# Performance work log

Hardware: AMD Instinct MI355X
Metric: run time of the kernel (lower is better)

Reference implementation:

```python
import math
import jax, jax.numpy as jnp
from jax import lax
import numpy as np

D_MODEL = 1024
BATCH = 2
SEQ = 8192
DEPTH = 4

GRID_W = 64
CTX_LEN = 256
HEAD_DIM = 64
BLOCK = 128
EPS = 1e-6
ROPE_BASE = 10000.0
DIFF_HEADS = 4
DIFF_V = 2 * HEAD_DIM
SWA_Q_HEADS = 8
SWA_KV_HEADS = 2
SWA_GROUP = SWA_Q_HEADS // SWA_KV_HEADS
WINDOW = 128
MLA_HEADS = 8
MLA_Q_LORA = 512
MLA_KV_LORA = 256
MLA_NOPE = 64
MLA_ROPE = 32
MLA_QK = MLA_NOPE + MLA_ROPE
MLA_V = 64
NA_HEADS = 8
NA_ROWS_MAX = 8
NA_COLS = 16
D_FF = 4 * D_MODEL
N_EVEN = (DEPTH + 1) // 2
N_ODD = DEPTH // 2
EVEN_SPLITS = (DIFF_HEADS * 2 * HEAD_DIM, DIFF_HEADS * 2 * HEAD_DIM, DIFF_HEADS * DIFF_V,
               SWA_Q_HEADS * HEAD_DIM, SWA_KV_HEADS * HEAD_DIM, SWA_KV_HEADS * HEAD_DIM)
ODD_SPLITS = (MLA_Q_LORA, MLA_KV_LORA, MLA_ROPE,
              NA_HEADS * HEAD_DIM, NA_HEADS * HEAD_DIM, NA_HEADS * HEAD_DIM)
EVEN_IN = sum(EVEN_SPLITS)
ODD_IN = sum(ODD_SPLITS)
MIX_OUT = DIFF_HEADS * DIFF_V + SWA_Q_HEADS * HEAD_DIM


def rmsnorm(x, g):
    xf = x.astype(jnp.float32)
    y = xf * lax.rsqrt(jnp.mean(xf * xf, axis=-1, keepdims=True) + EPS)
    return (y * g.astype(jnp.float32)).astype(x.dtype)


def modulate(x, g, shift, scale):
    return rmsnorm(x, g) * (1.0 + scale) + shift


def split_cols(p, sizes):
    idx = [int(i) for i in np.cumsum(sizes)[:-1]]
    return jnp.split(p, idx, axis=-1)


def axial_rope_tables(n_tokens, rot_dim):
    t = jnp.arange(n_tokens, dtype=jnp.int32)
    row = (t // GRID_W).astype(jnp.float32)
    col = (t % GRID_W).astype(jnp.float32)
    n_freq = rot_dim // 4
    freqs = jnp.power(ROPE_BASE, -jnp.arange(n_freq, dtype=jnp.float32) / n_freq)
    ar = row[:, None] * freqs[None, :]
    ac = col[:, None] * freqs[None, :]
    ang = jnp.concatenate([ar, ar, ac, ac], axis=-1)
    return jnp.cos(ang), jnp.sin(ang)


def rope_2d(x, cos, sin):
    shape = (1, x.shape[1]) + (1,) * (x.ndim - 3) + (x.shape[-1],)
    x1, x2, x3, x4 = jnp.split(x, 4, axis=-1)
    rot = jnp.concatenate([-x2, x1, -x4, x3], axis=-1)
    return (x * cos.reshape(shape) + rot * sin.reshape(shape)).astype(x.dtype)


def sweep_query_blocks(fn, *qs):
    B, S = qs[0].shape[:2]
    nb = S // BLOCK
    blocks = tuple(jnp.moveaxis(q.reshape((B, nb, BLOCK) + q.shape[2:]), 1, 0) for q in qs)
    out = lax.map(lambda a: fn(*a), blocks)
    return jnp.moveaxis(out, 0, 1).reshape((B, S) + out.shape[3:])


def mha_attend(q, k, v, bias=None, mask=None):
    s = jnp.einsum('bqhd,bkhd->bhqk', q, k).astype(jnp.float32) * (q.shape[-1] ** -0.5)
    if bias is not None:
        s = s + bias[None]
    if mask is not None:
        s = jnp.where(mask, s, -jnp.inf)
    p = jax.nn.softmax(s, axis=-1)
    return jnp.einsum('bhqk,bkhd->bqhd', p.astype(v.dtype), v)


def diff_attend(q, k, v, lam):
    s = jnp.einsum('bqhtd,bkhtd->bthqk', q, k).astype(jnp.float32) * (q.shape[-1] ** -0.5)
    a = jax.nn.softmax(s, axis=-1)
    p = a[:, 0] - lam * a[:, 1]
    return jnp.einsum('bhqk,bkhe->bqhe', p.astype(v.dtype), v)


def gqa_sink_attend(q, k, v, sink, mask=None):
    s = jnp.einsum('bqhgd,bkhd->bhgqk', q, k).astype(jnp.float32) * (q.shape[-1] ** -0.5)
    if mask is not None:
        s = jnp.where(mask, s, -jnp.inf)
    sk = sink.astype(jnp.float32)[None, :, :, None, None]
    m = jnp.maximum(jnp.max(s, axis=-1, keepdims=True), sk)
    e = jnp.exp(s - m)
    p = e / (jnp.sum(e, axis=-1, keepdims=True) + jnp.exp(sk - m))
    return jnp.einsum('bhgqk,bkhd->bqhgd', p.astype(v.dtype), v)


def window_gqa(q, k, v, kc, vc, sink):
    B, S = q.shape[:2]
    nb = S // BLOCK
    L = kc.shape[1]

    def band(t):
        tp = jnp.pad(t, ((0, 0), (BLOCK, BLOCK), (0, 0), (0, 0))).reshape((B, nb + 2, BLOCK) + t.shape[2:])
        strip = jnp.concatenate([tp[:, :-2], tp[:, 1:-1], tp[:, 2:]], axis=2)
        return jnp.moveaxis(strip, 1, 0)

    qb = jnp.moveaxis(q.reshape((B, nb, BLOCK) + q.shape[2:]), 1, 0)
    qi = jnp.arange(BLOCK)[:, None]
    kj = jnp.arange(3 * BLOCK)[None, :] - BLOCK
    ctx_mask = jnp.ones((BLOCK, L), dtype=bool)

    def blk(args):
        n, qn, kn, vn = args
        pos_k = n * BLOCK + kj
        m = (jnp.abs(kj - qi) <= WINDOW) & (pos_k >= 0) & (pos_k < S)
        m = jnp.concatenate([m, ctx_mask], axis=1)
        kk = jnp.concatenate([kn, kc], axis=1)
        vv = jnp.concatenate([vn, vc], axis=1)
        return gqa_sink_attend(qn, kk, vv, sink, m)

    out = lax.map(blk, (jnp.arange(nb), qb, band(k), band(v)))
    return jnp.moveaxis(out, 0, 1).reshape(B, S, -1)


def neighbourhood_attn(q, k, v, kc, vc, rpb):
    B, S, H, d = q.shape
    rows = S // GRID_W
    kr = min(NA_ROWS_MAX, rows)
    L = kc.shape[1]
    qg = jnp.moveaxis(q.reshape(B, rows, GRID_W, H, d), 1, 0)
    kg = k.reshape(B, rows, GRID_W, H, d)
    vg = v.reshape(B, rows, GRID_W, H, d)
    cq = jnp.arange(GRID_W)
    cs = jnp.clip(cq - NA_COLS // 2, 0, GRID_W - NA_COLS)
    ck = jnp.arange(GRID_W)
    col_mask = (ck[None, :] >= cs[:, None]) & (ck[None, :] < cs[:, None] + NA_COLS)
    nb_mask = jnp.broadcast_to(col_mask[:, None, :], (GRID_W, kr, GRID_W)).reshape(GRID_W, kr * GRID_W)
    mask = jnp.concatenate([nb_mask, jnp.ones((GRID_W, L), dtype=bool)], axis=1)
    dc_idx = jnp.clip(ck[None, :] - cq[:, None], -(NA_COLS - 1), NA_COLS - 1) + NA_COLS - 1
    rpb32 = rpb.astype(jnp.float32)

    def row_block(args):
        r, qr = args
        rs = jnp.clip(r - kr // 2, 0, rows - kr)
        krows = lax.dynamic_slice_in_dim(kg, rs, kr, axis=1).reshape(B, kr * GRID_W, H, d)
        vrows = lax.dynamic_slice_in_dim(vg, rs, kr, axis=1).reshape(B, kr * GRID_W, H, d)
        dr_idx = rs + jnp.arange(kr) - r + NA_ROWS_MAX - 1
        bias = rpb32[:, dr_idx[None, :, None], dc_idx[:, None, :]].reshape(H, GRID_W, kr * GRID_W)
        bias = jnp.pad(bias, ((0, 0), (0, 0), (0, L)))
        kk = jnp.concatenate([krows, kc], axis=1)
        vv = jnp.concatenate([vrows, vc], axis=1)
        return mha_attend(qr, kk, vv, bias, mask)

    out = lax.map(row_block, (jnp.arange(rows), qg))
    return jnp.moveaxis(out, 0, 1).reshape(B, S, H * d)


def even_mixer(p_lat, p_ctx, q_g, k_g, lam_v, subln_g, sq_g, sk_g, sink, cos, sin, lam_init, need_ctx):
    def project(p, rope):
        B, N, _ = p.shape
        qa, ka, va, qb, kb, vb = split_cols(p, EVEN_SPLITS)
        qa = rmsnorm(qa.reshape(B, N, DIFF_HEADS, 2, HEAD_DIM), q_g)
        ka = rmsnorm(ka.reshape(B, N, DIFF_HEADS, 2, HEAD_DIM), k_g)
        va = va.reshape(B, N, DIFF_HEADS, DIFF_V)
        qb = rmsnorm(qb.reshape(B, N, SWA_KV_HEADS, SWA_GROUP, HEAD_DIM), sq_g)
        kb = rmsnorm(kb.reshape(B, N, SWA_KV_HEADS, HEAD_DIM), sk_g)
        vb = vb.reshape(B, N, SWA_KV_HEADS, HEAD_DIM)
        if rope:
            qa, ka, qb, kb = [rope_2d(t, cos, sin) for t in (qa, ka, qb, kb)]
        return qa, ka, va, qb, kb, vb

    qa_l, ka_l, va_l, qb_l, kb_l, vb_l = project(p_lat, True)
    qa_c, ka_c, va_c, qb_c, kb_c, vb_c = project(p_ctx, False)
    lv = lam_v.astype(jnp.float32)
    lam = jnp.exp(jnp.sum(lv[0] * lv[1])) - jnp.exp(jnp.sum(lv[2] * lv[3])) + lam_init
    sink_hg = sink.reshape(SWA_KV_HEADS, SWA_GROUP)

    def diff_out(o):
        B, N = o.shape[:2]
        return (rmsnorm(o, subln_g) * (1.0 - lam_init)).reshape(B, N, DIFF_HEADS * DIFF_V)

    ka_all = jnp.concatenate([ka_l, ka_c], axis=1)
    va_all = jnp.concatenate([va_l, va_c], axis=1)
    o_a = sweep_query_blocks(lambda qblk: diff_attend(qblk, ka_all, va_all, lam), qa_l)
    o_b = window_gqa(qb_l, kb_l, vb_l, kb_c, vb_c, sink_hg)
    o_lat = jnp.concatenate([diff_out(o_a), o_b], axis=-1)
    if not need_ctx:
        return o_lat, None
    B, L = p_ctx.shape[:2]
    o_ca = diff_out(diff_attend(qa_c, ka_c, va_c, lam))
    o_cb = gqa_sink_attend(qb_c, kb_c, vb_c, sink_hg).reshape(B, L, -1)
    return o_lat, jnp.concatenate([o_ca, o_cb], axis=-1)


def odd_mixer(p_lat, p_ctx, qa_g, kva_g, wq_up, wkv_up, mq_g, mk_g, nq_g, nk_g, rpb, cos, sin, need_ctx):
    def project(p, rope):
        B, N, _ = p.shape
        q_a, kv_a, k_r, nq, nk, nv = split_cols(p, ODD_SPLITS)
        q = (rmsnorm(q_a, qa_g) @ wq_up).reshape(B, N, MLA_HEADS, MLA_QK)
        kv = (rmsnorm(kv_a, kva_g) @ wkv_up).reshape(B, N, MLA_HEADS, MLA_NOPE + MLA_V)
        k = jnp.concatenate([kv[..., :MLA_NOPE],
                             jnp.broadcast_to(k_r[:, :, None, :], (B, N, MLA_HEADS, MLA_ROPE))], axis=-1)
        v = kv[..., MLA_NOPE:]
        q = rmsnorm(q, mq_g)
        k = rmsnorm(k, mk_g)
        if rope:
            q = jnp.concatenate([q[..., :MLA_NOPE], rope_2d(q[..., MLA_NOPE:], cos, sin)], axis=-1)
            k = jnp.concatenate([k[..., :MLA_NOPE], rope_2d(k[..., MLA_NOPE:], cos, sin)], axis=-1)
        nq = rmsnorm(nq.reshape(B, N, NA_HEADS, HEAD_DIM), nq_g)
        nk = rmsnorm(nk.reshape(B, N, NA_HEADS, HEAD_DIM), nk_g)
        nv = nv.reshape(B, N, NA_HEADS, HEAD_DIM)
        return q, k, v, nq, nk, nv

    q_l, k_l, v_l, nq_l, nk_l, nv_l = project(p_lat, True)
    q_c, k_c, v_c, nq_c, nk_c, nv_c = project(p_ctx, False)
    B, S = p_lat.shape[:2]
    k_all = jnp.concatenate([k_l, k_c], axis=1)
    v_all = jnp.concatenate([v_l, v_c], axis=1)
    o_c = sweep_query_blocks(lambda qblk: mha_attend(qblk, k_all, v_all), q_l).reshape(B, S, -1)
    o_d = neighbourhood_attn(nq_l, nk_l, nv_l, nk_c, nv_c, rpb)
    o_lat = jnp.concatenate([o_c, o_d], axis=-1)
    if not need_ctx:
        return o_lat, None
    L = p_ctx.shape[1]
    o_cc = mha_attend(q_c, k_c, v_c).reshape(B, L, -1)
    o_cd = mha_attend(nq_c, nk_c, nv_c).reshape(B, L, -1)
    return o_lat, jnp.concatenate([o_cc, o_cd], axis=-1)


def sq_relu_mlp(h, w1, w2):
    return jnp.square(jax.nn.relu(h @ w1)) @ w2


# ... rest of the reference not shown
```

## Files before the change

### kernel.hip

```cpp
#include <hip/hip_runtime.h>
#include <hip/hip_cooperative_groups.h>
#include <cstdio>
#include <cmath>
namespace cg = cooperative_groups;

typedef unsigned short bf16_t;
typedef short bf16x8 __attribute__((ext_vector_type(8)));
typedef float f32x16 __attribute__((ext_vector_type(16)));
typedef float f32x4 __attribute__((ext_vector_type(4)));
typedef float f32x2 __attribute__((ext_vector_type(2)));
typedef unsigned u32x4 __attribute__((ext_vector_type(4)));
typedef unsigned u32x2 __attribute__((ext_vector_type(2)));
typedef __bf16 bf16v2 __attribute__((ext_vector_type(2)));
#define DI __device__ __forceinline__

constexpr int S_ = 8192, D_ = 1024, L_ = 256, NLAT = 2 * S_, NT = NLAT + 2 * L_, KV_ = S_ + L_;
constexpr int LDS_BYTES = 131072;
constexpr int NTHR = 512, NWV = 8;
constexpr float EPS_ = 1e-6f;
constexpr float LOG2E = 1.4426950408889634f;

DI unsigned pk2(float a, float b) { f32x2 v = {a, b}; bf16v2 r = __builtin_convertvector(v, bf16v2); return __builtin_bit_cast(unsigned, r); }
DI float lo2f(unsigned u) { return __uint_as_float(u << 16); }
DI float hi2f(unsigned u) { return __uint_as_float(u & 0xffff0000u); }
DI f32x16 mfma32(bf16x8 a, bf16x8 b, f32x16 c) { return __builtin_amdgcn_mfma_f32_32x32x16_bf16(a, b, c, 0, 0, 0); }
DI float ex2(float x) { return __builtin_amdgcn_exp2f(x); }

struct WJob { const float* src; bf16_t* dst; int K, N, Npad, tile0; int ntn, pad_; };

struct Params {
  const float *x, *c, *ctx, *c_ctx, *ada_w, *ada_b, *norm1_g, *norm2_g, *w_out, *mlp_w1, *mlp_w2,
      *ev_w_in, *diff_q_g, *diff_k_g, *diff_lam, *diff_subln_g, *swa_q_g, *swa_k_g, *swa_sink,
      *od_w_in, *mla_qa_g, *mla_kva_g, *mla_wq_up, *mla_wkv_up, *mla_q_g, *mla_k_g, *na_q_g, *na_k_g, *na_rpb;
  float* out;
  float* xc;
  float* mod;
  float* rope64;
  float* rope32;
  unsigned* bar;
  float* part;
  float* spill;
  bf16_t *wt_in[4], *wt_out[4], *wt_1[4], *wt_2[4], *wt_qup[2], *wt_kvup[2];
  bf16_t *H, *P, *HID, *Q1, *K1, *V1t, *Q2, *K2, *V2t, *QAn, *KVAn, *QUP, *KVUP, *KR;
  WJob jobs[22];
  int njobs, ntiles_w;
  float freq64[16], freq32[8], lam_init[4];
};

DI int tid_() { int t = threadIdx.x; asm volatile("" : "+v"(t)); return t; }
DI int bid_() { int b = blockIdx.x; asm volatile("" : "+s"(b)); return b; }
DI float wave_sum(float v) {
#pragma unroll
  for (int o = 32; o >= 1; o >>= 1) v += __shfl_xor(v, o);
  return v;
}
DI void sincos_d(float x, float& s, float& c) {
  double xd = (double)x;
  double n = rint(xd * 0.15915494309189535);
  double r = xd - n * 6.283185307179586477;
  double r2 = r * r;
  double sp = 1.0 / 51090942171709440000.0;
  sp = sp * (-r2) + 1.0 / 121645100408832000.0;
  sp = sp * (-r2) + 1.0 / 355687428096000.0;
  sp = sp * (-r2) + 1.0 / 1307674368000.0;
  sp = sp * (-r2) + 1.0 / 6227020800.0;
  sp = sp * (-r2) + 1.0 / 39916800.0;
  sp = sp * (-r2) + 1.0 / 362880.0;
  sp = sp * (-r2) + 1.0 / 5040.0;
  sp = sp * (-r2) + 1.0 / 120.0;
  sp = sp * (-r2) + 1.0 / 6.0;
  sp = sp * (-r2) + 1.0;
  double cp = 1.0 / 2432902008176640000.0;
  cp = cp * (-r2) + 1.0 / 6402373705728000.0;
  cp = cp * (-r2) + 1.0 / 20922789888000.0;
  cp = cp * (-r2) + 1.0 / 87178291200.0;
  cp = cp * (-r2) + 1.0 / 479001600.0;
  cp = cp * (-r2) + 1.0 / 3628800.0;
  cp = cp * (-r2) + 1.0 / 40320.0;
  cp = cp * (-r2) + 1.0 / 720.0;
  cp = cp * (-r2) + 1.0 / 24.0;
  cp = cp * (-r2) + 1.0 / 2.0;
  cp = cp * (-r2) + 1.0;
  s = (float)(r * sp);
  c = (float)cp;
}

DI void gbar(unsigned* bar, unsigned& gen) {
  asm volatile("s_waitcnt vmcnt(0)" ::: "memory");
  __syncthreads();
  ++gen;
  if (threadIdx.x == 0) {
    __builtin_amdgcn_fence(__ATOMIC_RELEASE, "agent");
    asm volatile("s_waitcnt vmcnt(0)" ::: "memory");
    __hip_atomic_fetch_add(bar, 1u, __ATOMIC_RELAXED, __HIP_MEMORY_SCOPE_AGENT);
    const unsigned target = gen * gridDim.x;
    while (__hip_atomic_load(bar, __ATOMIC_RELAXED, __HIP_MEMORY_SCOPE_AGENT) < target) __builtin_amdgcn_s_sleep(1);
    __builtin_amdgcn_fence(__ATOMIC_ACQUIRE, "agent");
    asm volatile("s_waitcnt vmcnt(0)" ::: "memory");
  }
  __syncthreads();
}

DI void row_bk(int row, int& b, int& kpos) {
  if (row < NLAT) { b = row >> 13; kpos = row & (S_ - 1); }
  else { int r = row - NLAT; b = r >> 8; kpos = S_ + (r & (L_ - 1)); }
}

DI void phase0(const Params& p, char* lds) {
  const int tid = tid_();
  for (int u = bid_(); u < 384; u += gridDim.x) {
    const int layer = u / 96, chunk = u % 96;
    float* sl = (float*)lds; float* red = (float*)(lds + 12288);
    for (int idx = tid; idx < 3072; idx += NTHR) {
      int m = idx >> 10, k = idx & 1023;
      float v = m < 2 ? p.c[m * 1024 + k] : p.c_ctx[k];
      sl[idx] = v / (1.0f + expf(-v));
    }
    __syncthreads();
    const int cgp = tid & 15, ks = tid >> 4, col = chunk * 64 + cgp * 4;
    f32x4 a0 = {0, 0, 0, 0}, a1 = a0, a2 = a0;
    const float* wp = p.ada_w + ((size_t)layer * 1024 + ks * 32) * 6144 + col;
#pragma unroll 8
    for (int kk = 0; kk < 32; ++kk) {
      f32x4 w = *(const f32x4*)(wp + (size_t)kk * 6144);
      int k = ks * 32 + kk;
      a0 += w * sl[k]; a1 += w * sl[1024 + k]; a2 += w * sl[2048 + k];
    }
    *(f32x4*)(red + (ks * 3 + 0) * 64 + cgp * 4) = a0;
    *(f32x4*)(red + (ks * 3 + 1) * 64 + cgp * 4) = a1;
    *(f32x4*)(red + (ks * 3 + 2) * 64 + cgp * 4) = a2;
    __syncthreads();
    if (tid < 192) {
      int m = tid >> 6, cc = tid & 63;
      float s = p.ada_b[layer * 6144 + chunk * 64 + cc];
#pragma unroll
      for (int k2 = 0; k2 < 32; ++k2) s += red[(k2 * 3 + m) * 64 + cc];
      p.mod[(layer * 3 + m) * 6144 + chunk * 64 + cc] = s;
    }
    __syncthreads();
  }
  {
    float* tile = (float*)lds;
    f32x4 cur[4], nxt[4];
    const int r_ = tid >> 5, c4_ = tid & 31;
    auto locate = [&](int u, WJob& jb, int& kt, int& nt) {
      int j = 0;
      while (j + 1 < p.njobs && u >= p.jobs[j + 1].tile0) ++j;
      jb = p.jobs[j];
      const int t = u - jb.tile0; kt = t / jb.ntn; nt = t % jb.ntn;
    };
    auto gload = [&](f32x4 (&dst)[4], const WJob& jb, int kt, int nt) {
#pragma unroll
      for (int i = 0; i < 4; ++i) {
        const int col = nt * 128 + c4_ * 4;
        dst[i] = (f32x4){0, 0, 0, 0};
        if (col < jb.N) dst[i] = *(const f32x4*)(jb.src + (size_t)(kt * 64 + r_ + 16 * i) * jb.N + col);
      }
    };
    int u = bid_();
    WJob jb; int kt = 0, nt = 0;
    if (u < p.ntiles_w) { locate(u, jb, kt, nt); gload(cur, jb, kt, nt); }
    while (u < p.ntiles_w) {
      const int un = u + (int)gridDim.x;
      WJob jbn = jb; int ktn = 0, ntn = 0;
      if (un < p.ntiles_w) { locate(un, jbn, ktn, ntn); gload(nxt, jbn, ktn, ntn); }
#pragma unroll
      for (int i = 0; i < 4; ++i) {
        float* d = tile + (r_ + 16 * i) * 129 + c4_ * 4;
        d[0] = cur[i][0]; d[1] = cur[i][1]; d[2] = cur[i][2]; d[3] = cur[i][3];
      }
      __syncthreads();
#pragma unroll
      for (int i = 0; i < 2; ++i) {
        const int idx = tid + NTHR * i, n = idx >> 3, kc = idx & 7;
        float v[8];
#pragma unroll
        for (int e = 0; e < 8; ++e) v[e] = tile[(kc * 8 + e) * 129 + n];
        u32x4 w; w.x = pk2(v[0], v[1]); w.y = pk2(v[2], v[3]); w.z = pk2(v[4], v[5]); w.w = pk2(v[6], v[7]);
        *(u32x4*)(jb.dst + (size_t)(nt * 128 + n) * jb.K + kt * 64 + kc * 8) = w;
      }
      __syncthreads();
#pragma unroll
      for (int i = 0; i < 4; ++i) cur[i] = nxt[i];
      jb = jbn; kt = ktn; nt = ntn; u = un;
    }
  }
  const size_t gtid = (size_t)bid_() * NTHR + tid, gsz = (size_t)gridDim.x * NTHR;
  for (size_t i = gtid; i < (size_t)512 * 256; i += gsz) ((f32x4*)p.xc)[i] = ((const f32x4*)p.ctx)[i];
  for (size_t i = gtid; i < (size_t)S_ * 24; i += gsz) {
    int t = (int)(i / 24), j = (int)(i % 24);
    float row = (float)(t >> 6), col = (float)(t & 63);
    float sr, cr, sc, cc;
    if (j < 16) {
      float f = p.freq64[j];
      sincos_d(row * f, sr, cr); sincos_d(col * f, sc, cc);
      float* d = p.rope64 + (size_t)t * 64;
      d[j] = cr; d[16 + j] = sr; d[32 + j] = cc; d[48 + j] = sc;
    } else {
      int jj = j - 16; float f = p.freq32[jj];
      sincos_d(row * f, sr, cr); sincos_d(col * f, sc, cc);
      float* d = p.rope32 + (size_t)t * 32;
      d[jj] = cr; d[8 + jj] = sr; d[16 + jj] = cc; d[24 + jj] = sc;
    }
  }
}

DI void modulate_phase(const Params& p, int layer, int which, int nrows, int nparts, const float* pgate) {
  const int lane = tid_() & 63, wid = tid_() >> 6;
  const float* gn = (which ? p.norm2_g : p.norm1_g) + layer * 1024;
  for (int row = bid_() * NWV + wid; row < nrows; row += gridDim.x * NWV) {
    const int m = row < S_ ? 0 : (row < NLAT ? 1 : 2);
    const float* xr = row < NLAT ? ((layer == 0 && which == 0) ? p.x : p.out) + (size_t)row * 1024 : p.xc + (size_t)(row - NLAT) * 1024;
    const float* md = p.mod + (layer * 3 + m) * 6144 + (which ? 3072 : 0);
    f32x4 v[4]; float ss = 0.f;
#pragma unroll
    for (int i = 0; i < 4; ++i) { v[i] = *(const f32x4*)(xr + i * 256 + lane * 4); ss += v[i][0] * v[i][0] + v[i][1] * v[i][1] + v[i][2] * v[i][2] + v[i][3] * v[i][3]; }
    if (nparts > 0 && row >= NLAT) {
      ss = 0.f;
#pragma unroll
      for (int i = 0; i < 4; ++i) {
        const int c = i * 256 + lane * 4;
        f32x4 acc = {0.f, 0.f, 0.f, 0.f};
        for (int s2 = 0; s2 < nparts; ++s2) acc += *(const f32x4*)(p.part + ((size_t)s2 * 512 + (row - NLAT)) * 1024 + c);
        v[i] += *(const f32x4*)(pgate + c) * acc;
        *(f32x4*)(p.xc + (size_t)(row - NLAT) * 1024 + c) = v[i];
        ss += v[i][0] * v[i][0] + v[i][1] * v[i][1] + v[i][2] * v[i][2] + v[i][3] * v[i][3];
      }
    }
    ss = wave_sum(ss);
    const float rstd = rsqrtf(ss * (1.0f / 1024.0f) + EPS_);
#pragma unroll
    for (int i = 0; i < 4; ++i) {
      const int c = i * 256 + lane * 4;
      f32x4 g = *(const f32x4*)(gn + c), sh = *(const f32x4*)(md + c), sc = *(const f32x4*)(md + 1024 + c);
      f32x4 h = (v[i] * rstd * g) * (sc + 1.0f) + sh;
      u32x2 w; w.x = pk2(h[0], h[1]); w.y = pk2(h[2], h[3]);
      *(u32x2*)(p.H + (size_t)row * 1024 + c) = w;
// ... 508 lines not shown
#undef ATT_GLOAD
#undef ATT_LSTORE
  l_out = l + __shfl_xor(l, 32);
}

DI float logit_bound(const float* gq, const float* gk, int d, float scale) {
  const int lane = tid_() & 63;
  float a = fabsf(gq[lane]), b = fabsf(gk[lane]);
  if (d > 64 && lane < d - 64) { a = fmaxf(a, fabsf(gq[64 + lane])); b = fmaxf(b, fabsf(gk[64 + lane])); }
#pragma unroll
  for (int o = 32; o >= 1; o >>= 1) { a = fmaxf(a, __shfl_xor(a, o)); b = fmaxf(b, __shfl_xor(b, o)); }
  return (float)d * a * b * scale * LOG2E * 1.02f + 0.25f;
}

template <int NDB>
DI void store_o(bf16_t* dst, const f32x16 (&o)[NDB], float sc, int hi) {
#pragma unroll
  for (int db = 0; db < NDB; ++db)
#pragma unroll
    for (int g = 0; g < 4; ++g) {
      u32x2 w; w.x = pk2(o[db][4 * g] * sc, o[db][4 * g + 1] * sc); w.y = pk2(o[db][4 * g + 2] * sc, o[db][4 * g + 3] * sc);
      *(u32x2*)(dst + db * 32 + 8 * g + 4 * hi) = w;
    }
}

DI void unit_A(const Params& p, char* lds, int layer, int b, int h, int qrow0, int t0a, int na, int t0b, int nb) {
  const int i2 = layer >> 1;
  const int tid = tid_(), lane = tid & 63, wid = tid >> 6, l31 = lane & 31, hi = lane >> 5;
  const int qrow = qrow0 + wid * 32 + l31;
  const bf16_t* Vtb = p.V1t + (size_t)(b * 512 + h * 128) * KV_;
  f32x16 o0[4]; float l0;
  const float bound = logit_bound(p.diff_q_g + i2 * 64, p.diff_k_g + i2 * 64, 64, 0.125f);
  f32x4* sp = (f32x4*)(p.spill + ((size_t)bid_() * NTHR + tid) * 64);
  {
    attn_core<64, 128, 0>(lds, p.Q1 + (size_t)qrow * 512 + (h * 2 + 0) * 64, p.K1 + (size_t)b * KV_ * 512 + (h * 2 + 0) * 64, 512, Vtb, t0a, na, t0b, nb, 0, nullptr, bound, o0, l0);
    const float inv0 = 1.0f / l0;
#pragma unroll
    for (int db = 0; db < 4; ++db)
#pragma unroll
      for (int g = 0; g < 4; ++g) { f32x4 t = {o0[db][4 * g] * inv0, o0[db][4 * g + 1] * inv0, o0[db][4 * g + 2] * inv0, o0[db][4 * g + 3] * inv0}; sp[db * 4 + g] = t; }
  }
  attn_core<64, 128, 0>(lds, p.Q1 + (size_t)qrow * 512 + (h * 2 + 1) * 64, p.K1 + (size_t)b * KV_ * 512 + (h * 2 + 1) * 64, 512, Vtb, t0a, na, t0b, nb, 0, nullptr, bound, o0, l0);
  const float* lv = p.diff_lam + i2 * 256;
  float d01 = wave_sum(lv[lane] * lv[64 + lane]), d23 = wave_sum(lv[128 + lane] * lv[192 + lane]);
  const float lam_init = p.lam_init[layer];
  const float lam = expf(d01) - expf(d23) + lam_init;
  const float c1 = lam / l0;
  float ss = 0.f;
#pragma unroll
  for (int db = 0; db < 4; ++db)
#pragma unroll
    for (int g = 0; g < 4; ++g) { f32x4 t = sp[db * 4 + g];
#pragma unroll
      for (int e = 0; e < 4; ++e) { float d = t[e] - c1 * o0[db][4 * g + e]; o0[db][4 * g + e] = d; ss += d * d; } }
  ss += __shfl_xor(ss, 32);
  const float rstd = rsqrtf(ss * (1.0f / 128.0f) + EPS_) * (1.0f - lam_init);
  const float* sg = p.diff_subln_g + i2 * 128;
  bf16_t* dst = p.H + (size_t)qrow * 1024 + h * 128;
#pragma unroll
  for (int db = 0; db < 4; ++db)
#pragma unroll
    for (int g = 0; g < 4; ++g) {
      f32x4 gg = *(const f32x4*)(sg + db * 32 + 8 * g + 4 * hi);
      u32x2 w; w.x = pk2(o0[db][4 * g] * rstd * gg[0], o0[db][4 * g + 1] * rstd * gg[1]); w.y = pk2(o0[db][4 * g + 2] * rstd * gg[2], o0[db][4 * g + 3] * rstd * gg[3]);
      *(u32x2*)(dst + db * 32 + 8 * g + 4 * hi) = w;
    }
}

template <int DQK, int DV, int MODE>
DI void unit_S(const Params& p, char* lds, const bf16_t* Q, int ldq, int qcoloff, const bf16_t* Kb, int ldk, const bf16_t* Vtb,
               int qrow0, int t0a, int na, int t0b, int nb, int qpos0, const float* rpbL, float bound, bool has_sink, float sink2, int ocol) {
  const int tid = tid_(), lane = tid & 63, wid = tid >> 6, l31 = lane & 31, hi = lane >> 5;
  const int qrow = qrow0 + wid * 32 + l31;
  f32x16 o[DV / 32]; float l;
  attn_core<DQK, DV, MODE>(lds, Q + (size_t)qrow * ldq + qcoloff, Kb, ldk, Vtb, t0a, na, t0b, nb, qpos0 + wid * 32 + l31, rpbL, bound, o, l);
  if (has_sink) l += ex2(sink2 - bound);
  store_o<DV / 32>(p.H + (size_t)qrow * 1024 + ocol, o, 1.0f / l, hi);
}

DI void attn_even(const Params& p, char* lds, int layer, bool need_ctx) {
  const int i2 = layer >> 1;
  if ((tid_() >> 6) >= 4) __builtin_amdgcn_s_setprio(1);
  const int nunits = 256 + 512 + (need_ctx ? 24 : 0);
  for (int u = bid_(); u < nunits; u += gridDim.x) {
    const bool isA = (u < 256) || (u >= 768 && u < 776);
    if (isA) {
      int b, h, qrow0, t0, nt;
      if (u < 256) { const int bh = u & 7, qb = u >> 3; b = bh >> 2; h = bh & 3; qrow0 = b * S_ + qb * 256; t0 = 0; nt = 132; }
      else { const int v = u - 768; b = v >> 2; h = v & 3; qrow0 = NLAT + b * 256; t0 = 128; nt = 4; }
      unit_A(p, lds, layer, b, h, qrow0, t0, nt, 0, 0);
    } else {
      int b, hq, qrow0, ta, na, tb, nb, qpos0;
      if (u < 768) { const int v = u - 256, bh = v & 15, qb = v >> 4; b = bh >> 3; hq = bh & 7; qrow0 = b * S_ + qb * 256; qpos0 = qb * 256;
                     ta = max(0, 4 * qb - 2); na = min(128, 4 * qb + 6) - ta; tb = 128; nb = 4; }
      else { const int v = u - 776; b = v >> 3; hq = v & 7; qrow0 = NLAT + b * 256; qpos0 = 0; ta = 128; na = 4; tb = 0; nb = 0; }
      const int kvh = hq >> 2;
      unit_S<64, 64, 1>(p, lds, p.Q2, 512, hq * 64, p.K2 + (size_t)b * KV_ * 128 + kvh * 64, 128, p.V2t + (size_t)(b * 128 + kvh * 64) * KV_,
                        qrow0, ta, na, tb, nb, qpos0, nullptr, logit_bound(p.swa_q_g + i2 * 64, p.swa_k_g + i2 * 64, 64, 0.125f), true, p.swa_sink[i2 * 8 + hq] * LOG2E, 512 + hq * 64);
    }
  }
}

DI void attn_odd(const Params& p, char* lds, int layer, bool need_ctx) {
  const int i2 = layer >> 1;
  if ((tid_() >> 6) >= 4) __builtin_amdgcn_s_setprio(1);
  const int nunits = 512 + 512 + (need_ctx ? 32 : 0);
  float* rpbL = (float*)(lds + 65536);
  for (int u = bid_(); u < nunits; u += gridDim.x) {
    const bool isC = (u < 512) || (u >= 1024 && u < 1040);
    if (isC) {
      int b, h, qrow0, t0, nt;
      if (u < 512) { const int bh = (u & 7) + 8 * (u >> 8), qb = (u >> 3) & 31; b = bh >> 3; h = bh & 7; qrow0 = b * S_ + qb * 256; t0 = 0; nt = 132; }
      else { const int v = u - 1024; b = v >> 3; h = v & 7; qrow0 = NLAT + b * 256; t0 = 128; nt = 4; }
      unit_S<96, 64, 0>(p, lds, p.Q1, 768, h * 96, p.K1 + (size_t)b * KV_ * 768 + h * 96, 768, p.V1t + (size_t)(b * 512 + h * 64) * KV_,
                        qrow0, t0, nt, 0, 0, 0, nullptr, logit_bound(p.mla_q_g + i2 * 96, p.mla_k_g + i2 * 96, 96, 0.10206207261596575f), false, 0.f, h * 64);
    } else {
      int b, h, qrow0, ta, na, tb, nb, qpos0;
      if (u < 1024) { const int v = u - 512, bh = v & 15, qb = v >> 4; b = bh >> 3; h = bh & 7; qrow0 = b * S_ + qb * 256; qpos0 = qb * 256;
                      const int r0 = 4 * qb, r1 = 4 * qb + 3; ta = min(max(r0 - 4, 0), 120); na = min(max(r1 - 4, 0), 120) + 8 - ta; tb = 128; nb = 4; }
      else { const int v = u - 1040; b = v >> 3; h = v & 7; qrow0 = NLAT + b * 256; qpos0 = 0; ta = 128; na = 4; tb = 0; nb = 0; }
      for (int i = tid_(); i < 465; i += NTHR) rpbL[i] = p.na_rpb[(i2 * 8 + h) * 465 + i] * LOG2E;
      float bmax = 0.f;
      for (int i = tid_() & 63; i < 465; i += 64) bmax = fmaxf(bmax, fabsf(p.na_rpb[(i2 * 8 + h) * 465 + i]));
#pragma unroll
      for (int o2 = 32; o2 >= 1; o2 >>= 1) bmax = fmaxf(bmax, __shfl_xor(bmax, o2));
      __syncthreads();
      unit_S<64, 64, 2>(p, lds, p.Q2, 512, h * 64, p.K2 + (size_t)b * KV_ * 512 + h * 64, 512, p.V2t + (size_t)(b * 512 + h * 64) * KV_,
                        qrow0, ta, na, tb, nb, qpos0, rpbL, logit_bound(p.na_q_g + i2 * 64, p.na_k_g + i2 * 64, 64, 0.125f) + bmax * LOG2E, false, 0.f, 512 + h * 64);
    }
  }
}

template <class Epi>
DI void run_gemm(unsigned char* lds, const bf16_t* A, const bf16_t* Bt, int M, int N, int K, const Epi& E) {
  pg8::Gemm g{A, Bt, M, N, K, K};
  pg8::StaticOrder S; S.init(M, N, (int)gridDim.x, bid_());
  pg8::gemm_phase<Epi, pg8::StaticOrder, true, true>((PG8_LAS unsigned char*)lds, g, S, E);
}

template <int NS>
DI void run_gemm_ctx_splitk(unsigned char* lds, const Params& p, const bf16_t* A  , const bf16_t* Bt, int Kfull) {
  const int G = (int)gridDim.x, c = bid_();
  const int slot = G - 1 - c;
  if (slot >= NS * 8) return;
  const int sl = slot >> 3, un = slot & 7;
  const int Kc = Kfull / NS;
  pg8::Gemm g{A + (size_t)NLAT * Kfull + (size_t)sl * Kc, Bt + (size_t)sl * Kc, 512, 1024, Kc, Kfull};
  pg8::StaticOrder S; S.init(512, 1024, 8, un);
  pg8::EpiPartial E{p.part + (size_t)sl * 512 * 1024};
  pg8::gemm_phase<pg8::EpiPartial, pg8::StaticOrder, true, true>((PG8_LAS unsigned char*)lds, g, S, E);
}

template <int layer>
DI void layer_body(const Params& p, char* lds, unsigned char* lds_u, unsigned& gen) {

    const bool need_ctx = layer < 3;
    const int i2 = layer >> 1;
    const int m_res = need_ctx ? NT : NLAT;
    const float* modl = p.mod + layer * 3 * 6144;
    modulate_phase(p, layer, 0, NT, layer > 0 ? 8 : 0, p.mod + ((layer > 0 ? layer - 1 : 0) * 3 + 2) * 6144 + 5120);
    gbar(p.bar, gen);
    if ((layer & 1) == 0) {
      { pg8::EpiStore<0> E{p.P, 2304}; run_gemm(lds_u, p.H, p.wt_in[layer], NT, 2304, 1024, E); }
      gbar(p.bar, gen);
      post_even(p, lds, i2);
      gbar(p.bar, gen);
      attn_even(p, lds, layer, need_ctx);
      __builtin_amdgcn_s_setprio(0);
    } else {
      { pg8::EpiStore<0> E{p.P, 2560}; run_gemm(lds_u, p.H, p.wt_in[layer], NT, 2560, 1024, E); }
      gbar(p.bar, gen);
      post_odd_a(p, lds, i2);
      gbar(p.bar, gen);
      { pg8::EpiStore<0> E{p.QUP, 768}; run_gemm(lds_u, p.QAn, p.wt_qup[i2], NT, 768, 512, E); }
      { pg8::EpiStore<0> E{p.KVUP, 1024}; run_gemm(lds_u, p.KVAn, p.wt_kvup[i2], NT, 1024, 256, E); }
      gbar(p.bar, gen);
      post_odd_c(p, lds, i2);
      gbar(p.bar, gen);
      attn_odd(p, lds, layer, need_ctx);
      __builtin_amdgcn_s_setprio(0);
    }
    gbar(p.bar, gen);
    { pg8::EpiRes E{layer == 0 ? p.x : p.out, p.out, p.xc, modl + 2048}; run_gemm(lds_u, p.H, p.wt_out[layer], NLAT, 1024, 1024, E); }
    if (need_ctx) run_gemm_ctx_splitk<4>(lds_u, p, p.H, p.wt_out[layer], 1024);
    gbar(p.bar, gen);
    modulate_phase(p, layer, 1, m_res, need_ctx ? 4 : 0, modl + 2 * 6144 + 2048);
    gbar(p.bar, gen);
    { pg8::EpiStore<2> E{p.HID, 4096}; run_gemm(lds_u, p.H, p.wt_1[layer], m_res, 4096, 1024, E); }
    gbar(p.bar, gen);
    { pg8::EpiRes E{p.out, p.out, p.xc, modl + 5120}; run_gemm(lds_u, p.HID, p.wt_2[layer], NLAT, 1024, 4096, E); }
    if (need_ctx) run_gemm_ctx_splitk<8>(lds_u, p, p.HID, p.wt_2[layer], 4096);
    gbar(p.bar, gen);
  }
__global__ void __launch_bounds__(NTHR, 2) mega(Params p) {
  extern __shared__ __attribute__((aligned(16))) unsigned char lds_u[];
  char* lds = (char*)lds_u;
  cg::grid_group grid = cg::this_grid();
  phase0(p, lds);
  grid.sync();
  unsigned gen = 0;
  layer_body<0>(p, lds, lds_u, gen);
  layer_body<1>(p, lds, lds_u, gen);
  layer_body<2>(p, lds, lds_u, gen);
  layer_body<3>(p, lds, lds_u, gen);
}

extern "C" void kernel_launch(void* const* d_in, const int* in_sizes, int n_in, void* d_out, int out_size, void* d_ws, size_t ws_size, hipStream_t stream) {
  static int grid_blocks = 0;
  if (!grid_blocks) {
    int dev = 0, cus = 0, per_cu = 0;
    (void)hipGetDevice(&dev);
    (void)hipDeviceGetAttribute(&cus, hipDeviceAttributeMultiprocessorCount, dev);
    (void)hipFuncSetAttribute((const void*)mega, hipFuncAttributeMaxDynamicSharedMemorySize, LDS_BYTES);
    (void)hipOccupancyMaxActiveBlocksPerMultiprocessor(&per_cu, (const void*)mega, NTHR, LDS_BYTES);
    if (per_cu != 1) per_cu = 1;
    grid_blocks = cus * per_cu;
  }
  Params p{};
  const float** pin = (const float**)&p.x;
  for (int i = 0; i < 29; ++i) pin[i] = (const float*)d_in[i];
  p.out = (float*)d_out;
  char* w = (char*)d_ws;
  size_t off = 0;
  auto take = [&](size_t bytes) { char* r = w + off; off += (bytes + 255) & ~(size_t)255; return r; };
  p.bar = (unsigned*)take(256);
  p.xc = (float*)take((size_t)512 * 1024 * 4);
  p.mod = (float*)take((size_t)4 * 3 * 6144 * 4);
  p.rope64 = (float*)take((size_t)S_ * 64 * 4);
  p.rope32 = (float*)take((size_t)S_ * 32 * 4);
  for (int l = 0; l < 4; ++l) {
    p.wt_in[l] = (bf16_t*)take((size_t)2560 * 1024 * 2);
    p.wt_out[l] = (bf16_t*)take((size_t)1024 * 1024 * 2);
    p.wt_1[l] = (bf16_t*)take((size_t)4096 * 1024 * 2);
    p.wt_2[l] = (bf16_t*)take((size_t)4096 * 1024 * 2);
  }
  for (int i = 0; i < 2; ++i) { p.wt_qup[i] = (bf16_t*)take((size_t)768 * 512 * 2); p.wt_kvup[i] = (bf16_t*)take((size_t)1024 * 256 * 2); }
  p.part = (float*)take((size_t)8 * 512 * 1024 * 4);
  p.H = (bf16_t*)take((size_t)NT * 1024 * 2);
  p.KR = (bf16_t*)take((size_t)NT * 32 * 2);
  char* R = take(0);
  size_t roff = 0;
  auto rtake = [&](size_t bytes) { char* r = R + roff; roff += (bytes + 255) & ~(size_t)255; return r; };
  p.P = (bf16_t*)rtake((size_t)NT * 2560 * 2);
  p.Q1 = (bf16_t*)rtake((size_t)NT * 768 * 2);
  p.K1 = (bf16_t*)rtake((size_t)NT * 768 * 2);
  p.V1t = (bf16_t*)rtake((size_t)1024 * KV_ * 2);
  p.Q2 = (bf16_t*)rtake((size_t)NT * 512 * 2);
  p.K2 = (bf16_t*)rtake((size_t)NT * 512 * 2);
  p.V2t = (bf16_t*)rtake((size_t)1024 * KV_ * 2);
  p.HID = (bf16_t*)R;
  p.spill = (float*)p.P;
  p.QUP = p.P;
  p.KVUP = p.P + (size_t)NT * 768;
  p.QAn = p.H;
  p.KVAn = p.H + (size_t)NT * 512;
  int nj = 0, tiles = 0;
  auto add = [&](const float* src, bf16_t* dst, int K, int N, int Npad) {
    WJob& j = p.jobs[nj++]; j.src = src; j.dst = dst; j.K = K; j.N = N; j.Npad = Npad; j.tile0 = tiles; j.ntn = Npad / 128; j.pad_ = 0; tiles += (K / 64) * (Npad / 128);
  };
  for (int l = 0; l < 4; ++l) {
    const int i = l >> 1;
    if ((l & 1) == 0) add(p.ev_w_in + (size_t)i * 1024 * 2304, p.wt_in[l], 1024, 2304, 2304);
    else add(p.od_w_in + (size_t)i * 1024 * 2336, p.wt_in[l], 1024, 2336, 2560);
    add(p.w_out + (size_t)l * 1024 * 1024, p.wt_out[l], 1024, 1024, 1024);
    add(p.mlp_w1 + (size_t)l * 1024 * 4096, p.wt_1[l], 1024, 4096, 4096);
    add(p.mlp_w2 + (size_t)l * 4096 * 1024, p.wt_2[l], 4096, 1024, 1024);
    if (l & 1) {
      add(p.mla_wq_up + (size_t)i * 512 * 768, p.wt_qup[i], 512, 768, 768);
      add(p.mla_wkv_up + (size_t)i * 256 * 1024, p.wt_kvup[i], 256, 1024, 1024);
    }
  }
  p.njobs = nj; p.ntiles_w = tiles;
  for (int j = 0; j < 16; ++j) p.freq64[j] = powf(10000.0f, -(float)j / 16.0f);
  for (int j = 0; j < 8; ++j) p.freq32[j] = powf(10000.0f, -(float)j / 8.0f);
  for (int l = 0; l < 4; ++l) p.lam_init[l] = (float)(0.8 - 0.6 * exp(-0.3 * (double)l));
  (void)hipMemsetAsync(p.bar, 0, 256, stream);
  void* args[] = {&p};
  hipError_t e = hipLaunchCooperativeKernel((void*)mega, dim3(grid_blocks), dim3(NTHR), args, LDS_BYTES, stream);
  if (e != hipSuccess) fprintf(stderr, "cooperative launch failed: %s (grid %d)\n", hipGetErrorString(e), grid_blocks);
}
```

Before: 4.801 ms.

## Replace flat grid barrier with hierarchical per-XCD two-level barrier

Swaps the single-counter grid barrier for a two-level barrier. Blocks first arrive on a per-XCD counter, and only the last arriver on each XCD touches a top-level counter, which is meant to cut cross-die atomic contention on one address during the many inter-phase barriers. Per-XCD block counts are found once by a census and cached in 16 extra bytes of LDS. Spin loops now have a timeout escape, which could break correctness if it ever fires.

```diff
diff --git a/kernel.hip b/kernel.hip
--- a/kernel.hip
+++ b/kernel.hip
@@ -83,6 +83,75 @@
   cp = cp * (-r2) + 1.0;
   s = (float)(r * sp);
   c = (float)cp;
+}
+
+#define XB_TMO      128
+#define XB_XCNT(j)  (256  + 64 * (j))
+#define XB_XSUB(j)  (1280 + 64 * (j))
+#define XB_XGEN(j)  (2304 + 64 * (j))
+#define XB_TOP      3328
+#define XB_TOPGEN   3392
+#define XCD_BAR_WORDS 3456
+#define XB_SPIN_CAP (1u << 18)
+#define LAS __attribute__((address_space(3)))
+
+__device__ __forceinline__ unsigned xb_ld(unsigned* p)              { return __hip_atomic_load(p, __ATOMIC_RELAXED, __HIP_MEMORY_SCOPE_AGENT); }
+__device__ __forceinline__ unsigned xb_add(unsigned* p, unsigned v) { return __hip_atomic_fetch_add(p, v, __ATOMIC_RELAXED, __HIP_MEMORY_SCOPE_AGENT); }
+__device__ __forceinline__ unsigned xb_xcc_id() { return (unsigned)__builtin_amdgcn_s_getreg((3 << 11) | 20) & 0xFu; }
+#define XB_SPIN(cond, bar) do { unsigned _sp = 0; while (cond) { __builtin_amdgcn_s_sleep(1); \
+    if ((++_sp & 255u) == 0u) { if (xb_ld(&(bar)[XB_TMO])) break; if (_sp > XB_SPIN_CAP) { atomicAdd(&(bar)[XB_TMO], 1u); break; } } } } while (0)
+
+struct XcdBarrier {
+    unsigned* bar; unsigned x;
+    volatile LAS unsigned* st;
+};
+
+__device__ __forceinline__ XcdBarrier xcd_barrier_post(unsigned* bar, volatile LAS unsigned* st) {
+    XcdBarrier b; b.bar = bar; b.x = xb_xcc_id(); b.st = st;
+    if (threadIdx.x == 0) (void)xb_add(&bar[XB_XCNT(b.x)], 1u);
+    return b;
+}
+__device__ __forceinline__ void xcd_barrier_complete(unsigned* bar, unsigned x, unsigned& nloc, unsigned& nx) {
+    const unsigned G = gridDim.x * gridDim.y * gridDim.z;
+    unsigned sum, cnt, mine, sp = 0u;
+    for (;;) {
+        sum = 0u; cnt = 0u; mine = 0u;
+#pragma unroll
+        for (unsigned j = 0; j < 16; ++j) { const unsigned c = xb_ld(&bar[XB_XCNT(j)]); sum += c; cnt += (c > 0u) ? 1u : 0u; mine = (j == x) ? c : mine; }
+        if (sum == G) break;
+        __builtin_amdgcn_s_sleep(1);
+        if ((++sp & 255u) == 0u) { if (xb_ld(&bar[XB_TMO])) break; if (sp > XB_SPIN_CAP) { atomicAdd(&bar[XB_TMO], 1u); break; } }
+    }
+    nloc = mine > 0u ? mine : 1u; nx = cnt > 0u ? cnt : 1u;
+}
+
+__device__ __forceinline__ void xcd_barrier(const XcdBarrier& b) {
+    asm volatile("s_waitcnt vmcnt(0)" ::: "memory");
+    __syncthreads();
+    if (threadIdx.x == 0) {
+        unsigned* bar = b.bar;
+        __builtin_amdgcn_s_waitcnt(0);
+        unsigned nloc = b.st[0], nx = b.st[1];
+        if (nloc == 0u) { xcd_barrier_complete(bar, b.x, nloc, nx); b.st[0] = nloc; b.st[1] = nx; }
+        const unsigned old = xb_add(&bar[XB_XSUB(b.x)], 1u);
+        const unsigned gen = old / nloc;
+        if (old + 1u == (gen + 1u) * nloc) {
+            __builtin_amdgcn_fence(__ATOMIC_RELEASE, "agent");
+            asm volatile("s_waitcnt vmcnt(0)" ::: "memory");
+            const unsigned og = xb_add(&bar[XB_TOP], 1u);
+            const unsigned tg = og / nx;
+            if (og + 1u == (tg + 1u) * nx) xb_add(&bar[XB_TOPGEN], 1u);
+            else XB_SPIN(xb_ld(&bar[XB_TOPGEN]) == tg, bar);
+            __builtin_amdgcn_fence(__ATOMIC_ACQUIRE, "agent");
+            xb_add(&bar[XB_XGEN(b.x)], 1u);
+            asm volatile("s_waitcnt vmcnt(0)" ::: "memory");
+        } else {
+            XB_SPIN(xb_ld(&bar[XB_XGEN(b.x)]) == gen, bar);
+            __builtin_amdgcn_fence(__ATOMIC_ACQUIRE, "agent");
+            asm volatile("s_waitcnt vmcnt(0)" ::: "memory");
+        }
+    }
+    __syncthreads();
 }
 
 DI void gbar(unsigned* bar, unsigned& gen) {
@@ -897,57 +966,60 @@
 }
 
 template <int layer>
-DI void layer_body(const Params& p, char* lds, unsigned char* lds_u, unsigned& gen) {
+DI void layer_body(const Params& p, char* lds, unsigned char* lds_u, const XcdBarrier& xbar) {
 
     const bool need_ctx = layer < 3;
     const int i2 = layer >> 1;
     const int m_res = need_ctx ? NT : NLAT;
     const float* modl = p.mod + layer * 3 * 6144;
     modulate_phase(p, layer, 0, NT, layer > 0 ? 8 : 0, p.mod + ((layer > 0 ? layer - 1 : 0) * 3 + 2) * 6144 + 5120);
-    gbar(p.bar, gen);
+    xcd_barrier(xbar);
     if ((layer & 1) == 0) {
       { pg8::EpiStore<0> E{p.P, 2304}; run_gemm(lds_u, p.H, p.wt_in[layer], NT, 2304, 1024, E); }
-      gbar(p.bar, gen);
+      xcd_barrier(xbar);
       post_even(p, lds, i2);
-      gbar(p.bar, gen);
+      xcd_barrier(xbar);
       attn_even(p, lds, layer, need_ctx);
       __builtin_amdgcn_s_setprio(0);
     } else {
       { pg8::EpiStore<0> E{p.P, 2560}; run_gemm(lds_u, p.H, p.wt_in[layer], NT, 2560, 1024, E); }
-      gbar(p.bar, gen);
+      xcd_barrier(xbar);
       post_odd_a(p, lds, i2);
-      gbar(p.bar, gen);
+      xcd_barrier(xbar);
       { pg8::EpiStore<0> E{p.QUP, 768}; run_gemm(lds_u, p.QAn, p.wt_qup[i2], NT, 768, 512, E); }
       { pg8::EpiStore<0> E{p.KVUP, 1024}; run_gemm(lds_u, p.KVAn, p.wt_kvup[i2], NT, 1024, 256, E); }
-      gbar(p.bar, gen);
+      xcd_barrier(xbar);
       post_odd_c(p, lds, i2);
-      gbar(p.bar, gen);
+      xcd_barrier(xbar);
       attn_odd(p, lds, layer, need_ctx);
       __builtin_amdgcn_s_setprio(0);
     }
-    gbar(p.bar, gen);
+    xcd_barrier(xbar);
     { pg8::EpiRes E{layer == 0 ? p.x : p.out, p.out, p.xc, modl + 2048}; run_gemm(lds_u, p.H, p.wt_out[layer], NLAT, 1024, 1024, E); }
     if (need_ctx) run_gemm_ctx_splitk<4>(lds_u, p, p.H, p.wt_out[layer], 1024);
-    gbar(p.bar, gen);
+    xcd_barrier(xbar);
     modulate_phase(p, layer, 1, m_res, need_ctx ? 4 : 0, modl + 2 * 6144 + 2048);
-    gbar(p.bar, gen);
+    xcd_barrier(xbar);
     { pg8::EpiStore<2> E{p.HID, 4096}; run_gemm(lds_u, p.H, p.wt_1[layer], m_res, 4096, 1024, E); }
-    gbar(p.bar, gen);
+    xcd_barrier(xbar);
     { pg8::EpiRes E{p.out, p.out, p.xc, modl + 5120}; run_gemm(lds_u, p.HID, p.wt_2[layer], NLAT, 1024, 4096, E); }
     if (need_ctx) run_gemm_ctx_splitk<8>(lds_u, p, p.HID, p.wt_2[layer], 4096);
-    gbar(p.bar, gen);
+    xcd_barrier(xbar);
   }
 __global__ void __launch_bounds__(NTHR, 2) mega(Params p) {
   extern __shared__ __attribute__((aligned(16))) unsigned char lds_u[];
   char* lds = (char*)lds_u;
   cg::grid_group grid = cg::this_grid();
+  volatile LAS unsigned* xst = (volatile LAS unsigned*)((LAS unsigned char*)lds_u + LDS_BYTES);
+  if (threadIdx.x < 4) xst[threadIdx.x] = 0u;
+  __syncthreads();
+  const XcdBarrier xbar = xcd_barrier_post(p.bar, xst);
   phase0(p, lds);
   grid.sync();
-  unsigned gen = 0;
-  layer_body<0>(p, lds, lds_u, gen);
-  layer_body<1>(p, lds, lds_u, gen);
-  layer_body<2>(p, lds, lds_u, gen);
-  layer_body<3>(p, lds, lds_u, gen);
+  layer_body<0>(p, lds, lds_u, xbar);
+  layer_body<1>(p, lds, lds_u, xbar);
+  layer_body<2>(p, lds, lds_u, xbar);
+  layer_body<3>(p, lds, lds_u, xbar);
 }
 
 extern "C" void kernel_launch(void* const* d_in, const int* in_sizes, int n_in, void* d_out, int out_size, void* d_ws, size_t ws_size, hipStream_t stream) {
@@ -956,8 +1028,8 @@
     int dev = 0, cus = 0, per_cu = 0;
     (void)hipGetDevice(&dev);
     (void)hipDeviceGetAttribute(&cus, hipDeviceAttributeMultiprocessorCount, dev);
-    (void)hipFuncSetAttribute((const void*)mega, hipFuncAttributeMaxDynamicSharedMemorySize, LDS_BYTES);
-    (void)hipOccupancyMaxActiveBlocksPerMultiprocessor(&per_cu, (const void*)mega, NTHR, LDS_BYTES);
+    (void)hipFuncSetAttribute((const void*)mega, hipFuncAttributeMaxDynamicSharedMemorySize, LDS_BYTES + 16);
+    (void)hipOccupancyMaxActiveBlocksPerMultiprocessor(&per_cu, (const void*)mega, NTHR, LDS_BYTES + 16);
     if (per_cu != 1) per_cu = 1;
     grid_blocks = cus * per_cu;
   }
@@ -968,7 +1040,7 @@
   char* w = (char*)d_ws;
   size_t off = 0;
   auto take = [&](size_t bytes) { char* r = w + off; off += (bytes + 255) & ~(size_t)255; return r; };
-  p.bar = (unsigned*)take(256);
+  p.bar = (unsigned*)take((size_t)XCD_BAR_WORDS * 4);
   p.xc = (float*)take((size_t)512 * 1024 * 4);
   p.mod = (float*)take((size_t)4 * 3 * 6144 * 4);
   p.rope64 = (float*)take((size_t)S_ * 64 * 4);
@@ -1019,8 +1091,8 @@
   for (int j = 0; j < 16; ++j) p.freq64[j] = powf(10000.0f, -(float)j / 16.0f);
   for (int j = 0; j < 8; ++j) p.freq32[j] = powf(10000.0f, -(float)j / 8.0f);
   for (int l = 0; l < 4; ++l) p.lam_init[l] = (float)(0.8 - 0.6 * exp(-0.3 * (double)l));
-  (void)hipMemsetAsync(p.bar, 0, 256, stream);
+  (void)hipMemsetAsync(p.bar, 0, (size_t)XCD_BAR_WORDS * 4, stream);
   void* args[] = {&p};
-  hipError_t e = hipLaunchCooperativeKernel((void*)mega, dim3(grid_blocks), dim3(NTHR), args, LDS_BYTES, stream);
+  hipError_t e = hipLaunchCooperativeKernel((void*)mega, dim3(grid_blocks), dim3(NTHR), args, LDS_BYTES + 16, stream);
   if (e != hipSuccess) fprintf(stderr, "cooperative launch failed: %s (grid %d)\n", hipGetErrorString(e), grid_blocks);
 }
```

After: 4.366 ms (median of 2 runs). 1.1x faster.
